# Kernel optimization log

Hardware: AMD Instinct MI355X
Metric: run time of the kernel (lower is better)

Reference implementation:

```python
"""Hybrid decoder layer: macaron SwiGLU half-FFN -> gated parallel token mixers
(multi-scale causal pooling | forgetting attention | memory cross-attention) ->
macaron SwiGLU half-FFN.

Inputs:  x   (BATCH, SEQ, D_MODEL) float32 residual stream
         mem (BATCH, MEM_LEN, D_MODEL) float32 fixed memory tokens
         per-layer parameters stacked on a leading DEPTH axis.
Output:  (BATCH, SEQ, D_MODEL)
"""
import jax, jax.numpy as jnp
from jax import lax
import numpy as np

D_MODEL = 2048
BATCH = 16
SEQ = 2048
DEPTH = 1

MEM_LEN = 256
D_FF = 5632
POOL_GROUPS = 4
POOL_GROUP_DIM = 128
POOL_WIDTH = POOL_GROUPS * POOL_GROUP_DIM
POOL_WINDOWS = (2, 4, 8, 16)
FOX_HEADS = 16
FOX_HEAD_DIM = 64
FOX_WIDTH = FOX_HEADS * FOX_HEAD_DIM
MEM_HEADS = 4
MEM_HEAD_DIM = 128
MEM_WIDTH = MEM_HEADS * MEM_HEAD_DIM
N_BRANCHES = 3
GATE_WIDTH = N_BRANCHES * D_MODEL
Q_BLOCK = 128
EPS = 1e-6
IN_SPLITS = (POOL_WIDTH, FOX_WIDTH, FOX_WIDTH, FOX_WIDTH, FOX_HEADS, MEM_WIDTH, GATE_WIDTH)
IN_WIDTH = sum(IN_SPLITS)


def rmsnorm(x, g):
    xf = x.astype(jnp.float32)
    y = xf * lax.rsqrt(jnp.mean(xf * xf, axis=-1, keepdims=True) + EPS)
    return (y * g.astype(jnp.float32)).astype(x.dtype)


def swiglu_half_ffn(x, norm_g, w_gate_up, w_down):
    h = rmsnorm(x, norm_g)
    gate, up = jnp.split(h @ w_gate_up, 2, axis=-1)
    return 0.5 * ((jax.nn.silu(gate) * up) @ w_down)


def causal_window_mean(u, w):
    S = u.shape[1]
    cs = jnp.cumsum(u.astype(jnp.float32), axis=1)
    lagged = jnp.pad(cs, ((0, 0), (w, 0), (0, 0)))[:, :S]
    count = jnp.minimum(jnp.arange(1, S + 1), w).astype(jnp.float32)
    return ((cs - lagged) / count[None, :, None]).astype(u.dtype)


def pool_mixer(u, pool_w, pool_scale):
    B, S, _ = u.shape
    groups = u.reshape(B, S, POOL_GROUPS, POOL_GROUP_DIM)
    pooled = jnp.stack([causal_window_mean(groups[:, :, g], POOL_WINDOWS[g])
                        for g in range(POOL_GROUPS)], axis=2)
    mixed = jnp.einsum('bsgc,gcd->bsgd', pooled - groups, pool_w)
    return mixed.reshape(B, S, POOL_WIDTH) * pool_scale


def forgetting_attention(q, k, v, log_f):
    B, S, H, Dh = q.shape
    c = jnp.cumsum(log_f, axis=1).transpose(0, 2, 1)
    scale = Dh ** -0.5
    outs = []
    for i in range(S // Q_BLOCK):
        q0, q1 = i * Q_BLOCK, (i + 1) * Q_BLOCK
        logits = jnp.einsum('bqhd,bkhd->bhqk', q[:, q0:q1], k[:, :q1]).astype(jnp.float32) * scale
        logits = logits + c[:, :, q0:q1, None] - c[:, :, None, :q1]
        causal = (q0 + jnp.arange(Q_BLOCK))[:, None] >= jnp.arange(q1)[None, :]
        logits = jnp.where(causal[None, None], logits, -jnp.inf)
        p = jax.nn.softmax(logits, axis=-1).astype(v.dtype)
        outs.append(jnp.einsum('bhqk,bkhd->bqhd', p, v[:, :q1]))
    return jnp.concatenate(outs, axis=1)


def memory_attention(q, k, v):
    scale = q.shape[-1] ** -0.5
    logits = jnp.einsum('bshd,bmhd->bhsm', q, k).astype(jnp.float32) * scale
    p = jax.nn.softmax(logits, axis=-1).astype(v.dtype)
    return jnp.einsum('bhsm,bmhd->bshd', p, v)


def setup_inputs(seed: int = 0) -> dict:
    key = jax.random.key(seed)
    ks = jax.random.split(key, 24)
    nrm = lambda k, shape, fan_in: jax.random.normal(k, shape, jnp.float32) * fan_in ** -0.5
    gain = lambda k, shape: 1.0 + 0.1 * jax.random.normal(k, shape, jnp.float32)
    L = DEPTH
    return {
        "x": jax.random.normal(ks[0], (BATCH, SEQ, D_MODEL), jnp.float32),
        "mem": jax.random.normal(ks[1], (BATCH, MEM_LEN, D_MODEL), jnp.float32),
        "ffn1_norm": gain(ks[2], (L, D_MODEL)),
        "ffn1_w_gate_up": nrm(ks[3], (L, D_MODEL, 2 * D_FF), D_MODEL),
        "ffn1_w_down": nrm(ks[4], (L, D_FF, D_MODEL), D_FF),
        "mix_norm": gain(ks[5], (L, D_MODEL)),
        "mem_norm": gain(ks[6], (L, D_MODEL)),
        "w_in": nrm(ks[7], (L, D_MODEL, IN_WIDTH), D_MODEL),
        "b_forget": 2.0 + 0.1 * jax.random.normal(ks[8], (L, FOX_HEADS), jnp.float32),
        "pool_w": nrm(ks[9], (L, POOL_GROUPS, POOL_GROUP_DIM, POOL_GROUP_DIM), POOL_GROUP_DIM),
        "pool_scale": gain(ks[10], (L, POOL_WIDTH)),
        "w_pool_up": nrm(ks[11], (L, POOL_WIDTH, D_MODEL), POOL_WIDTH),
        "fox_q_norm": gain(ks[12], (L, FOX_HEAD_DIM)),
        "fox_k_norm": gain(ks[13], (L, FOX_HEAD_DIM)),
        "w_fox_o": nrm(ks[14], (L, FOX_WIDTH, D_MODEL), FOX_WIDTH),
        "w_mem_kv": nrm(ks[15], (L, D_MODEL, 2 * MEM_WIDTH), D_MODEL),
        "mem_q_norm": gain(ks[16], (L, MEM_HEAD_DIM)),
        "mem_k_norm": gain(ks[17], (L, MEM_HEAD_DIM)),
        "w_mem_o": nrm(ks[18], (L, MEM_WIDTH, D_MODEL), MEM_WIDTH),
        "w_out": nrm(ks[19], (L, D_MODEL, D_MODEL), D_MODEL),
        "ffn2_norm": gain(ks[20], (L, D_MODEL)),
        "ffn2_w_gate_up": nrm(ks[21], (L, D_MODEL, 2 * D_FF), D_MODEL),
        "ffn2_w_down": nrm(ks[22], (L, D_FF, D_MODEL), D_FF),
    }


def reference(x, mem, ffn1_norm, ffn1_w_gate_up, ffn1_w_down, mix_norm, mem_norm, w_in,
              b_forget, pool_w, pool_scale, w_pool_up, fox_q_norm, fox_k_norm, w_fox_o,
              w_mem_kv, mem_q_norm, mem_k_norm, w_mem_o, w_out,
              ffn2_norm, ffn2_w_gate_up, ffn2_w_down):
    B, S, _ = x.shape
    M = mem.shape[1]
    split_idx = list(np.cumsum(IN_SPLITS)[:-1])
    for l in range(DEPTH):
        x = x + swiglu_half_ffn(x, ffn1_norm[l], ffn1_w_gate_up[l], ffn1_w_down[l])

        h = rmsnorm(x, mix_norm[l])
        u_pool, q_f, k_f, v_f, f_logit, q_m, gate_logit = jnp.split(h @ w_in[l], split_idx, axis=-1)

        y_pool = pool_mixer(u_pool, pool_w[l], pool_scale[l]) @ w_pool_up[l]

        q_f = rmsnorm(q_f.reshape(B, S, FOX_HEADS, FOX_HEAD_DIM), fox_q_norm[l])
        k_f = rmsnorm(k_f.reshape(B, S, FOX_HEADS, FOX_HEAD_DIM), fox_k_norm[l])
        v_f = v_f.reshape(B, S, FOX_HEADS, FOX_HEAD_DIM)
        log_f = jax.nn.log_sigmoid(f_logit.astype(jnp.float32) + b_forget[l].astype(jnp.float32))
        y_fox = forgetting_attention(q_f, k_f, v_f, log_f).reshape(B, S, FOX_WIDTH) @ w_fox_o[l]

        k_m, v_m = jnp.split(rmsnorm(mem, mem_norm[l]) @ w_mem_kv[l], 2, axis=-1)
        q_m = rmsnorm(q_m.reshape(B, S, MEM_HEADS, MEM_HEAD_DIM), mem_q_norm[l])
        k_m = rmsnorm(k_m.reshape(B, M, MEM_HEADS, MEM_HEAD_DIM), mem_k_norm[l])
        v_m = v_m.reshape(B, M, MEM_HEADS, MEM_HEAD_DIM)
        y_mem = memory_attention(q_m, k_m, v_m).reshape(B, S, MEM_WIDTH) @ w_mem_o[l]

        g_pool, g_fox, g_mem = jnp.split(jax.nn.sigmoid(gate_logit), N_BRANCHES, axis=-1)
        merged = g_pool * y_pool + g_fox * y_fox + g_mem * y_mem
        x = x + merged @ w_out[l]

        x = x + swiglu_half_ffn(x, ffn2_norm[l], ffn2_w_gate_up[l], ffn2_w_down[l])
    return x
```

## Files before the change

### kernel.hip

```cpp
#define MK_N_LAUNCHES 1
#include <hip/hip_runtime.h>
#include <hip/hip_cooperative_groups.h>
namespace cg = cooperative_groups;
#include <hip/hip_runtime.h>
#include <cstdio>
#include <cstdint>
namespace pg8 {
#define PG8_LAS __attribute__((address_space(3)))
typedef unsigned short bf16_t;
typedef short bf16x8 __attribute__((ext_vector_type(8)));
typedef float f32x4 __attribute__((ext_vector_type(4)));
typedef unsigned u32x4 __attribute__((ext_vector_type(4)));
constexpr int BM = 256, BK = 64, HALF = 128, HTB = HALF * BK * 2  , STAGE_BYTES = 8 * HTB, NXCD = 8, WGM = 8;

__host__ __device__ __forceinline__ int lds_byte(int r, int c) { const int st = (r >> 4) * 2 + (c >> 5), rr = r & 15, cc = c & 31, ob = rr * 64 + cc * 2; return st * 1024 + (ob ^ (((ob >> 9) & 1) << 5)); }
__host__ __device__ __forceinline__ void stage_rc(int b, int& R, int& C) { const int st = b / 1024, sb = b % 1024, swz = sb ^ (((sb >> 9) & 1) << 5); R = (st >> 1) * 16 + swz / 64; C = (st & 1) * 32 + (swz % 64) / 2; }
__host__ __device__ __forceinline__ int perm32(int rho) { const int n = rho >> 4, i = rho & 15; return 8 * (i >> 2) + 4 * n + (i & 3); }

struct Unit { int pm, pn; };
struct Gemm { const bf16_t* A; const bf16_t* Bt; int M, N, K; };

struct StaticOrder {
    int nM, nN, nwg, G, c;
    __host__ __device__ void init(int M, int N, int G_, int c_) { nM = M / BM; nN = N / BM; nwg = nM * nN; G = G_; c = c_; }
// ... 44 lines not shown
    }
};
__device__ __forceinline__ float sigm_f(float g) { return __builtin_amdgcn_rcpf(1.0f + __builtin_amdgcn_exp2f(-1.4426950408889634f * g)); }
__device__ __forceinline__ float silu_f(float g) { return g * sigm_f(g); }
__device__ __forceinline__ float sigm2_f(float x) { return __builtin_amdgcn_rcpf(1.0f + __builtin_amdgcn_exp2f(-x)); }
__device__ __forceinline__ float gate_f(float x) { return fmaxf(sigm2_f(x), 1e-18f); }
__device__ __forceinline__ float bf_lo(unsigned w) { return __uint_as_float(w << 16); }
__device__ __forceinline__ float bf_hi(unsigned w) { return __uint_as_float(w & 0xffff0000u); }
__device__ __forceinline__ float logsig_f(float x) { return fminf(x, 0.f) - 0.6931471805599453f * __builtin_amdgcn_logf(1.0f + __builtin_amdgcn_exp2f(-1.4426950408889634f * fabsf(x))); }

struct EpiSwiGLU {
    static constexpr bool PERM = true, AFTER_DRAIN = false, HOOK = false; static constexpr int H1 = -1, H2 = -1;
    bf16_t* O; int ldc; const float* ssq;
    __device__ __forceinline__ void operator()(const f32x4 (&acc)[2][2][4][2], const Unit& u, int wr, int wc, int fr, int fq) const {
        const int row0 = u.pm * BM + wr * 64 + fr, col0 = u.pn * HALF + wc * 32 + 8 * fq;
#pragma unroll
        for (int ai = 0; ai < 2; ++ai)
#pragma unroll
            for (int m = 0; m < 4; ++m) { bf16_t* p = O + (size_t)(row0 + ai * HALF + m * 16) * ldc + col0;
                const float rs = ssq ? 1.0f / sqrtf(ssq[row0 + ai * HALF + m * 16] * (1.0f / 2048.0f) + 1e-6f) : 1.0f;
                const f32x4 g0 = acc[ai][0][m][0] * rs, g1 = acc[ai][0][m][1] * rs, u0 = acc[ai][1][m][0] * rs, u1 = acc[ai][1][m][1] * rs;
                u32x4 w; w.x = cvt_pk_bf16(g0[0] * sigm2_f(g0[0]) * u0[0], g0[1] * sigm2_f(g0[1]) * u0[1]); w.y = cvt_pk_bf16(g0[2] * sigm2_f(g0[2]) * u0[2], g0[3] * sigm2_f(g0[3]) * u0[3]);
                w.z = cvt_pk_bf16(g1[0] * sigm2_f(g1[0]) * u1[0], g1[1] * sigm2_f(g1[1]) * u1[1]); w.w = cvt_pk_bf16(g1[2] * sigm2_f(g1[2]) * u1[2], g1[3] * sigm2_f(g1[3]) * u1[3]);
                *(u32x4*)p = w; }
    }
};
struct EpiResid {
    static constexpr bool PERM = true, AFTER_DRAIN = false, HOOK = false; static constexpr int H1 = -1, H2 = -1;
    const float* basef; const bf16_t* baseb; float* outf; bf16_t* outb; float* ssq; int ldc; float alpha;
    __device__ __forceinline__ void operator()(const f32x4 (&acc)[2][2][4][2], const Unit& u, int wr, int wc, int fr, int fq) const {
        const int col0 = u.pn * BM + wc * 32 + 8 * fq;
#pragma unroll
        for (int ai = 0; ai < 2; ++ai) {
            f32x4 bf0[4][2], bf1[4][2]; u32x4 bq[4][2];
#pragma unroll
            for (int m = 0; m < 4; ++m)
#pragma unroll
                for (int bj = 0; bj < 2; ++bj) { const size_t idx = (size_t)(u.pm * BM + ai * HALF + wr * 64 + m * 16 + fr) * ldc + col0 + bj * HALF;
                    if (basef) { bf0[m][bj] = *(const f32x4*)(basef + idx); bf1[m][bj] = *(const f32x4*)(basef + idx + 4); } else bq[m][bj] = *(const u32x4*)(baseb + idx); }
#pragma unroll
            for (int m = 0; m < 4; ++m) { const int row = u.pm * BM + ai * HALF + wr * 64 + m * 16 + fr; const size_t off = (size_t)row * ldc + col0; float ss = 0.f;
#pragma unroll
                for (int bj = 0; bj < 2; ++bj) { const size_t idx = off + bj * HALF; f32x4 b0, b1;
                    if (basef) { b0 = bf0[m][bj]; b1 = bf1[m][bj]; }
                    else { const u32x4 q = bq[m][bj]; b0 = (f32x4){bf_lo(q.x), bf_hi(q.x), bf_lo(q.y), bf_hi(q.y)}; b1 = (f32x4){bf_lo(q.z), bf_hi(q.z), bf_lo(q.w), bf_hi(q.w)}; }
                    const f32x4 v0 = b0 + acc[ai][bj][m][0] * alpha, v1 = b1 + acc[ai][bj][m][1] * alpha;
                    if (outf) { *(f32x4*)(outf + idx) = v0; *(f32x4*)(outf + idx + 4) = v1; }
                    if (outb) { u32x4 w; w.x = cvt_pk_bf16(v0[0], v0[1]); w.y = cvt_pk_bf16(v0[2], v0[3]); w.z = cvt_pk_bf16(v1[0], v1[1]); w.w = cvt_pk_bf16(v1[2], v1[3]); *(u32x4*)(outb + idx) = w; }
                    ss += ((v0[0] * v0[0] + v0[1] * v0[1]) + (v0[2] * v0[2] + v0[3] * v0[3])) + ((v1[0] * v1[0] + v1[1] * v1[1]) + (v1[2] * v1[2] + v1[3] * v1[3])); }
                if (ssq) { ss += __shfl_xor(ss, 16); ss += __shfl_xor(ss, 32); if (fq == 0) (void)__hip_atomic_fetch_add(ssq + row, ss, __ATOMIC_RELAXED, __HIP_MEMORY_SCOPE_AGENT); } } }
    }
};
struct EpiWin {
    static constexpr bool PERM = true, AFTER_DRAIN = false, HOOK = false; static constexpr int H1 = -1, H2 = -1;
    bf16_t *UP, *QF, *KF, *VF, *QM, *GATE; float* LOGF; const float* bfg; const float* ssq; const float *gq, *gk, *gm; PG8_LAS float* X;
    __device__ __forceinline__ void operator()(const f32x4 (&acc)[2][2][4][2], const Unit& u, int wr, int wc, int fr, int fq) const {
        const int pn = u.pn, row0 = u.pm * BM + wr * 64 + fr;
        if (pn == 40) {
            if (wc == 0 && fq < 2) {
                const f32x4 b0 = *(const f32x4*)(bfg + 8 * fq), b1 = *(const f32x4*)(bfg + 8 * fq + 4);
#pragma unroll
                for (int ai = 0; ai < 2; ++ai)
#pragma unroll
                    for (int m = 0; m < 4; ++m) { float* p = LOGF + (size_t)(row0 + ai * HALF + m * 16) * 16 + 8 * fq;
                        const float rs = 1.0f / sqrtf(ssq[row0 + ai * HALF + m * 16] * (1.0f / 2048.0f) + 1e-6f);
                        const f32x4 v0 = acc[ai][0][m][0] * rs + b0, v1 = acc[ai][0][m][1] * rs + b1;
                        *(f32x4*)p = (f32x4){logsig_f(v0[0]), logsig_f(v0[1]), logsig_f(v0[2]), logsig_f(v0[3])};
                        *(f32x4*)(p + 4) = (f32x4){logsig_f(v1[0]), logsig_f(v1[1]), logsig_f(v1[2]), logsig_f(v1[3])}; }
            }
            return;
        }
        bf16_t* O; int ldc, colt; bool sg = false; int hn = 0; const float* gain = nullptr; float hscale = 1.f;
        if (pn < 2) { O = UP; ldc = 512; colt = pn * BM; } else if (pn < 6) { O = QF; ldc = 1024; colt = (pn - 2) * BM; hn = 1; gain = gq; hscale = 0.125f * 1.4426950408889634f; }
        else if (pn < 10) { O = KF; ldc = 1024; colt = (pn - 6) * BM; hn = 1; gain = gk; }
        else if (pn < 14) { O = VF; ldc = 1024; colt = (pn - 10) * BM; } else if (pn < 16) { O = QM; ldc = 512; colt = (pn - 14) * BM; hn = 2; gain = gm; hscale = 0.08838834764831845f * 1.4426950408889634f; }
        else { O = GATE; ldc = 6144; colt = (pn - 16) * BM; sg = true; }
        const int col0 = colt + wc * 32 + 8 * fq;
        float rsv[2][4];
#pragma unroll
        for (int ai = 0; ai < 2; ++ai)
#pragma unroll
            for (int m = 0; m < 4; ++m) rsv[ai][m] = 1.0f / sqrtf(ssq[row0 + ai * HALF + m * 16] * (1.0f / 2048.0f) + 1e-6f);
        if (hn) {
// ... 244 lines not shown
  kf[4]=*(const __attribute__((address_space(3))) bf16x8*)(kp+4096); kf[5]=*(const __attribute__((address_space(3))) bf16x8*)(kp+4608);
  kf[6]=*(const __attribute__((address_space(3))) bf16x8*)(kp+6144); kf[7]=*(const __attribute__((address_space(3))) bf16x8*)(kp+6656);
}
__device__ __forceinline__ void kload2(bf16x8*kf,lds_cptr kp,int j){ kf[2*j]=*(const __attribute__((address_space(3))) bf16x8*)(kp+j*2048); kf[2*j+1]=*(const __attribute__((address_space(3))) bf16x8*)(kp+j*2048+512); }
__device__ __forceinline__ s16x4 vtr(lds_cptr p){ return __builtin_bit_cast(s16x4,__builtin_amdgcn_ds_read_tr16_b64_v4i16((__attribute__((address_space(3))) v4i16_t*)p)); }
__device__ __forceinline__ float rowmax(const f32x16&p0,const f32x16&p1){
  float a=max3f(p0[0],p0[1],p1[0]),b=max3f(p0[2],p0[3],p1[1]);a=max3f(a,p1[2],p1[3]);
  #pragma unroll
  for(int r=4;r<16;r+=4){a=max3f(a,p0[r],p0[r+1]);b=max3f(b,p0[r+2],p0[r+3]);a=max3f(a,p1[r],p1[r+1]);b=max3f(b,p1[r+2],p1[r+3]);}
  const float m=max2f(a,b);
  auto rr=__builtin_amdgcn_permlane32_swap(__float_as_uint(m),__float_as_uint(m),false,false);
  return max2f(__uint_as_float(rr[0]),__uint_as_float(rr[1]));
}
__device__ __forceinline__ void pv(f32x16*o,int vb,bf16x8 pa0,bf16x8 pa1,bf16x8 pa2,bf16x8 pa3){
  #pragma unroll
  for(int d0=0;d0<2;++d0){s16x4 lo[4],hi[4];
    #pragma unroll
    for(int ks=0;ks<4;++ks){
      asm volatile("ds_read_b64_tr_b16 %0,%1 offset:%c2":"=&v"(lo[ks]):"v"(vb),"i"(d0*4096+ks*1024):"memory");
      asm volatile("ds_read_b64_tr_b16 %0,%1 offset:%c2":"=&v"(hi[ks]):"v"(vb),"i"(d0*4096+ks*1024+512):"memory");}
    asm volatile("s_waitcnt lgkmcnt(0)":::"memory");SBAR();
    #define PK(k) (bf16x8){lo[k][0],lo[k][1],lo[k][2],lo[k][3],hi[k][0],hi[k][1],hi[k][2],hi[k][3]}
    o[d0]=__builtin_amdgcn_mfma_f32_32x32x16_bf16(pa0,PK(0),o[d0],0,0,0);
    o[d0]=__builtin_amdgcn_mfma_f32_32x32x16_bf16(pa1,PK(1),o[d0],0,0,0);
    o[d0]=__builtin_amdgcn_mfma_f32_32x32x16_bf16(pa2,PK(2),o[d0],0,0,0);
    o[d0]=__builtin_amdgcn_mfma_f32_32x32x16_bf16(pa3,PK(3),o[d0],0,0,0);
    #undef PK
  }
}

#ifndef ATTN_STORE16
#define ATTN_STORE16(p,v) (*(u32x4*)(p)=(v))
#endif
template<int THRL> __device__ __forceinline__ void attn_unit(int b,int h,int qb,const bf16*Q,const bf16*__restrict__ K,const bf16*__restrict__ V,bf16*O,const float*__restrict__ CL,char*shm){
  const int tid=threadIdx.x,lane=tid&63,r32=lane&31,hi=lane>>5; const int wid=__builtin_amdgcn_readfirstlane(tid>>6);
  const long rowbase=(long)b*SEQ; const int q0=qb*QB;
  const bf16*Qw=Q+(rowbase+q0+wid*QBLK)*DM+h*D;
  const bf16*Kh=K+rowbase*DM+h*D,*Vh=V+rowbase*DM+h*D;
  const unsigned lds0=(unsigned)(uintptr_t)shm;
  float*wsf=(float*)(shm+LDS_WS)+wid*64;
  typedef __attribute__((address_space(3))) float lds_f32; typedef float f32x4_t __attribute__((ext_vector_type(4)));
  lds_f32*kbl3=(lds_f32*)((__attribute__((address_space(3))) char*)shm+LDS_KB);
  const float clq=-kbl3[qb*QB+wid*QBLK+(lane&31)];
  const bf16*ksrc=Kh+(long)lane*DM+wid*8;
  const bf16*vsrc=Vh+(long)(16*(wid&3)+(lane>>2))*DM+(wid>>2)*32+(lane&3)*8;
  const unsigned kdst=lds0+LDS_K+wid*1024, vdst=lds0+LDS_V+wid*1024;
  #define DMA_K(t,slot) glds16(ksrc+(long)(t)*KVBLK*DM,(unsigned)__builtin_amdgcn_readfirstlane(kdst+(slot)))
  #define DMA_V(t,slot) glds16(vsrc+(long)(t)*KVBLK*DM,(unsigned)__builtin_amdgcn_readfirstlane(vdst+(slot)))
  const int vb0=(int)(lds0+LDS_V)+((lane>>4)&1)*32+(lane&3)*8+(4*hi+((lane&15)>>2))*64;
  const char*Kbase=shm+LDS_K; bf16x8 kf[8];
  const lds_cptr shm3=(lds_cptr)shm; const lds_cptr kp0=shm3+LDS_K+hi*1024+r32*16; const lds_cptr vp0=shm3+LDS_V+((lane>>4)&1)*32+(lane&3)*8+(4*hi+((lane&15)>>2))*64;
  const int NT=(q0+QB)/KVBLK;
  DMA_K(0,0);DMA_V(0,0);DMA_K(1,SLOTB);
  bf16x8 qr[4];
  #pragma unroll
  for(int d0=0;d0<4;++d0)qr[d0]=*reinterpret_cast<const bf16x8*>(&Qw[(long)r32*DM+d0*16+hi*8]);
  float mhat=-clq,l_reg=0.f;f32x16 o[2];o[0]=f32x16{};o[1]=f32x16{};
  #define KINIT(X0,X1,t) do{ const __attribute__((address_space(3))) f32x4_t* kb_=(const __attribute__((address_space(3))) f32x4_t*)(kbl3+(t)*KVBLK+4*hi); \
    _Pragma("unroll") for(int g_=0;g_<4;++g_){ const f32x4_t ka_=kb_[2*g_], kc_=kb_[2*g_+8]; \
      X0[4*g_]=ka_[0]-mhat;X0[4*g_+1]=ka_[1]-mhat;X0[4*g_+2]=ka_[2]-mhat;X0[4*g_+3]=ka_[3]-mhat; X1[4*g_]=kc_[0]-mhat;X1[4*g_+1]=kc_[1]-mhat;X1[4*g_+2]=kc_[2]-mhat;X1[4*g_+3]=kc_[3]-mhat; } }while(0)
  const int qrel=wid*QBLK+r32;
  #define CMASK(P0,P1,t) do{int jb_=(t)-(NT-4); if(jb_>=0)cmask(P0,P1,jb_,qrel,hi);}while(0)
  bool resc=false;
  #define START(P0,P1) do{ const float rm=rowmax(P0,P1); resc=false; \
    { const float dl=rm; mhat=fadd_s(mhat,dl); \
      _Pragma("unroll") for(int r=0;r<16;++r){P0[r]=fsub_s(P0[r],dl);P1[r]=fsub_s(P1[r],dl);} \
      } \
    _Pragma("unroll") for(int r=0;r<16;++r)P0[r]=__builtin_amdgcn_exp2f(P0[r]); }while(0)
  #define RESC() do{ if(resc){ asm volatile("s_waitcnt lgkmcnt(0)":::"memory"); \
      _Pragma("unroll") for(int d_=0;d_<2;++d_) _Pragma("unroll") for(int r=0;r<16;++r)o[d_][r]*=wsf[crow(r,hi)]; } }while(0)
  f32x16 pA0,pA1,pB0,pB1;
  int sl_prev=0,sl_cur=0,sl_next=SLOTB;
  #define ROT() do{sl_prev=sl_cur;sl_cur=sl_next;sl_next=(sl_next==(NSLOT-1)*SLOTB)?0:sl_next+SLOTB;}while(0)
  DMA_K(2,2*SLOTB);
  WAIT_BAR(3);
  KINIT(pA0,pA1,0);qkt(pA0,pA1,Kbase,qr,r32,hi);asm volatile("s_nop 15\n\ts_nop 7":"+v"(pA0),"+v"(pA1));CMASK(pA0,pA1,0);
  START(pA0,pA1);
  _Pragma("unroll") for(int r=0;r<16;++r)pA1[r]=__builtin_amdgcn_exp2f(pA1[r]);
  KINIT(pB0,pB1,1);
  WAIT_BAR(0);
  DMA_K(3,0);DMA_V(1,SLOTB);
  ROT();
  kload8(kf,kp0+sl_cur);
  WAIT_BAR(2);
  s16x4 vlo[8],vhi[8]; u32x4 pw0,pw1,pw2,pw3;
  #define PKW(P,B) cvtpk_s(P[B],P[B+1])
  #define PAF(k) __builtin_bit_cast(bf16x8,pw##k)
  #define VFR(i) (bf16x8){vlo[i][0],vlo[i][1],vlo[i][2],vlo[i][3],vhi[i][0],vhi[i][1],vhi[i][2],vhi[i][3]}
  #define PIN(x) asm volatile("":"+v"(x))
  #define MX3(a,b,c) __builtin_fmaxf(__builtin_fmaxf((a),(b)),(c))
  #define GAPA(MF,A0,A1,A2,A3,W0,W1,PW) do{ MF; sacc+=A0; sacc+=A1; sacc+=A2; sacc+=A3; PIN(sacc); W0; W1; PIN(PW); SBAR(); }while(0)
  #define EX(v) __builtin_amdgcn_exp2f(v)
  #define GAPB(MF,X,B) do{ MF; X[B]=EX(X[B]); X[B+1]=EX(X[B+1]); X[B+2]=EX(X[B+2]); X[B+3]=EX(X[B+3]); PIN(X); SBAR(); }while(0)
  #define VRD(i) do{ vlo[i]=vtr(vp_+(((i)>>2)*4096+((i)&3)*1024)); vhi[i]=vtr(vp_+(((i)>>2)*4096+((i)&3)*1024+512)); }while(0)
  #define KRD(G,j) do{ if(G){ kload2(kf,kp0+sl_next,j); SBAR(); } }while(0)
  #define STEP(C0,C1,P0,P1,t,GK,GV,GL) do{ SBAR(); \
    const lds_cptr vp_=vp0+sl_prev; \
    VRD(0); SBAR(); float sacc=(P0[0]+P0[1]); \
    GAPA(C0=__builtin_amdgcn_mfma_f32_32x32x16_bf16(kf[0],qr[0],C0,0,0,0), P0[2],P0[3],P0[4],P0[5],     pw0[0]=PKW(P0,0), pw0[1]=PKW(P0,2), pw0); \
    VRD(4); SBAR(); GAPA(C1=__builtin_amdgcn_mfma_f32_32x32x16_bf16(kf[1],qr[0],C1,0,0,0), P0[6],P0[7],P0[8],P0[9],     pw0[2]=PKW(P0,4), pw0[3]=PKW(P0,6), pw0); \
    VRD(1); SBAR(); GAPA(C0=__builtin_amdgcn_mfma_f32_32x32x16_bf16(kf[2],qr[1],C0,0,0,0),   P0[10],P0[11],P0[12],P0[13], pw1[0]=PKW(P0,8), pw1[1]=PKW(P0,10), pw1); \
    VRD(5); SBAR(); GAPA(C1=__builtin_amdgcn_mfma_f32_32x32x16_bf16(kf[3],qr[1],C1,0,0,0),   P0[14],P0[15],P1[0],P1[1],   pw1[2]=PKW(P0,12),pw1[3]=PKW(P0,14), pw1); \
    VRD(2); SBAR(); GAPA(C0=__builtin_amdgcn_mfma_f32_32x32x16_bf16(kf[4],qr[2],C0,0,0,0),   P1[2],P1[3],P1[4],P1[5],     pw2[0]=PKW(P1,0), pw2[1]=PKW(P1,2), pw2); \
    VRD(6); SBAR(); GAPA(C1=__builtin_amdgcn_mfma_f32_32x32x16_bf16(kf[5],qr[2],C1,0,0,0),   P1[6],P1[7],P1[8],P1[9],     pw2[2]=PKW(P1,4), pw2[3]=PKW(P1,6), pw2); \
    VRD(3); SBAR(); GAPA(C0=__builtin_amdgcn_mfma_f32_32x32x16_bf16(kf[6],qr[3],C0,0,0,0),   P1[10],P1[11],P1[12],P1[13], pw3[0]=PKW(P1,8), pw3[1]=PKW(P1,10), pw3); \
    VRD(7); SBAR(); GAPA(C1=__builtin_amdgcn_mfma_f32_32x32x16_bf16(kf[7],qr[3],C1,0,0,0),   P1[14],P1[15],0.f,0.f,       pw3[2]=PKW(P1,12),pw3[3]=PKW(P1,14), pw3); \
    l_reg+=sacc; \
    if(GK){DMA_K((t)+3,sl_cur);} if(GV){DMA_V((t)+1,sl_next);} \
    CMASK(C0,C1,t); \
    { float a=MX3(C0[0],C0[1],C1[0]),b=MX3(C0[2],C0[3],C1[1]); a=MX3(a,C1[2],C1[3]); \
      _Pragma("unroll") for(int r=4;r<16;r+=4){a=MX3(a,C0[r],C0[r+1]);b=MX3(b,C0[r+2],C0[r+3]);a=MX3(a,C1[r],C1[r+1]);b=MX3(b,C1[r+2],C1[r+3]);} \
      float rm=__builtin_fmaxf(a,b); { auto rr=__builtin_amdgcn_permlane32_swap(__float_as_uint(rm),__float_as_uint(rm),false,false); rm=__builtin_fmaxf(__uint_as_float(rr[0]),__uint_as_float(rr[1])); } \
      resc=false; \
      if(__builtin_expect(__any(rm>(float)THRL),0)){ const float dl=__builtin_fmaxf(rm,0.f); mhat+=dl; \
        _Pragma("unroll") for(int r=0;r<16;++r){C0[r]-=dl;C1[r]-=dl;} \
        const float f=__builtin_amdgcn_exp2f(-dl); l_reg*=f; if(hi==0)wsf[r32]=f; resc=true; } } \
    SBAR(); \
    GAPB(o[0]=__builtin_amdgcn_mfma_f32_32x32x16_bf16(PAF(0),VFR(0),o[0],0,0,0), C0,0); \
    GAPB(o[1]=__builtin_amdgcn_mfma_f32_32x32x16_bf16(PAF(0),VFR(4),o[1],0,0,0), C0,4); \
    KRD(GL,0); GAPB(o[0]=__builtin_amdgcn_mfma_f32_32x32x16_bf16(PAF(1),VFR(1),o[0],0,0,0), C0,8); \
    KRD(GL,1); GAPB(o[1]=__builtin_amdgcn_mfma_f32_32x32x16_bf16(PAF(1),VFR(5),o[1],0,0,0), C0,12); \
    KRD(GL,2); GAPB(o[0]=__builtin_amdgcn_mfma_f32_32x32x16_bf16(PAF(2),VFR(2),o[0],0,0,0), C1,0); \
    KRD(GL,3); GAPB(o[1]=__builtin_amdgcn_mfma_f32_32x32x16_bf16(PAF(2),VFR(6),o[1],0,0,0), C1,4); \
    GAPB(o[0]=__builtin_amdgcn_mfma_f32_32x32x16_bf16(PAF(3),VFR(3),o[0],0,0,0), C1,8); \
    GAPB(o[1]=__builtin_amdgcn_mfma_f32_32x32x16_bf16(PAF(3),VFR(7),o[1],0,0,0), C1,12); \
    if(GV){ KINIT(P0,P1,(t)+1); } \
    }while(0)
  int t=1;
  #undef CMASK
  #define CMASK(P0,P1,t) do{}while(0)
  for(;t+5<NT;t+=2){
    STEP(pB0,pB1,pA0,pA1,t,true,true,true);     WAIT_BAR(2); RESC(); ROT();
    STEP(pA0,pA1,pB0,pB1,t+1,true,true,true);   WAIT_BAR(2); RESC(); ROT();
  }
  #undef CMASK
  #define CMASK(P0,P1,t) do{int jb_=(t)-(NT-4); if(jb_>=0)cmask(P0,P1,jb_,qrel,hi);}while(0)
  #define ENDW(tt) do{ if((tt)+3<NT){WAIT_BAR(2);} else if((tt)+2<NT){WAIT_BAR(1);} else {WAIT_BAR(0);} }while(0)
  for(;t+1<NT;t+=2){
    STEP(pB0,pB1,pA0,pA1,t,(t+3<NT),(t+1<NT),(t+1<NT));       ENDW(t);   RESC(); ROT();
    STEP(pA0,pA1,pB0,pB1,t+1,(t+4<NT),(t+2<NT),(t+2<NT));     ENDW(t+1); RESC(); ROT();
  }
  STEP(pB0,pB1,pA0,pA1,NT-1,false,false,false); RESC();
  { float sacc=pB0[0]+pB0[1]; _Pragma("unroll") for(int r=2;r<16;++r)sacc+=pB0[r]; _Pragma("unroll") for(int r=0;r<16;++r)sacc+=pB1[r]; l_reg+=sacc;
    pw0=(u32x4){PKW(pB0,0),PKW(pB0,2),PKW(pB0,4),PKW(pB0,6)};pw1=(u32x4){PKW(pB0,8),PKW(pB0,10),PKW(pB0,12),PKW(pB0,14)};pw2=(u32x4){PKW(pB1,0),PKW(pB1,2),PKW(pB1,4),PKW(pB1,6)};pw3=(u32x4){PKW(pB1,8),PKW(pB1,10),PKW(pB1,12),PKW(pB1,14)};
    SBAR(); pv(o,vb0+sl_cur,PAF(0),PAF(1),PAF(2),PAF(3)); }
  #undef PKW
  #undef PAF
  #undef VFR
  #undef PIN
  #undef MX3
  #undef GAPA
  #undef GAPB
  #undef EX
  #undef VRD
  #undef KRD
  #undef STEP
  #undef ENDW
  {auto rr=__builtin_amdgcn_permlane32_swap(__float_as_uint(l_reg),__float_as_uint(l_reg),false,false);l_reg=__uint_as_float(rr[0])+__uint_as_float(rr[1]);}
  if(hi==0)wsf[32+r32]=l_reg;asm volatile("s_waitcnt lgkmcnt(0)":::"memory");
  float rli[16];
  #pragma unroll
  for(int r=0;r<16;++r)rli[r]=__builtin_amdgcn_rcpf(wsf[32+crow(r,hi)]);
  bf16*Ow=O+(rowbase+q0+wid*QBLK)*OPITCH+h*D;
  { bf16*stg=(bf16*)(shm+LDS_OST)+wid*2048;
    #pragma unroll
    for(int r=0;r<16;++r){const int orow=crow(r,hi);
      #pragma unroll
      for(int d0=0;d0<2;++d0)stg[orow*64+d0*32+r32]=__float2bfloat16(o[d0][r]*rli[r]);}
    asm volatile("s_waitcnt lgkmcnt(0)":::"memory");
    #pragma unroll
    for(int i=0;i<4;++i){const int row=i*8+(lane>>3),ch=lane&7; const u32x4 v=*(const u32x4*)(stg+row*64+ch*8); ATTN_STORE16(Ow+(long)row*OPITCH+ch*8,v);} }
  asm volatile("s_waitcnt lgkmcnt(0)\n\ts_barrier":::"memory");
  #undef KINIT
  #undef DMA_K
  #undef DMA_V
  #undef CMASK
  #undef START
  #undef RESC
  #undef ROT
}
constexpr int ATTN_LDS_BYTES=LDS_BYTES;
struct AttnTensors { const bf16* Q; const bf16* K; const bf16* V; bf16* O; const float* CL; };
struct AttnUnit { int bh; int qb; };
struct StaticOrder {
  int vcu, G;
  __device__ __forceinline__ explicit StaticOrder(int grid,int v):vcu(v),G(grid){}
  __device__ __forceinline__ bool next(int i,AttnUnit&u)const{ const int bh=vcu+(i/NQB)*G; if(bh>=BATCH*NHEAD)return false; u.bh=bh; u.qb=NQB-1-(i%NQB); return true; }
  __device__ __forceinline__ void a_ready(const AttnUnit&)const{}
  __device__ __forceinline__ void done(const AttnUnit&)const{}
};
__device__ __forceinline__ void build_bias(int b,int h,const float*__restrict__ LOGF,char*shm){
  typedef __attribute__((address_space(3))) float lds_f32; typedef float f32x4_t __attribute__((ext_vector_type(4)));
  const int tid=threadIdx.x,lane=tid&63; const int wid=__builtin_amdgcn_readfirstlane(tid>>6);
  lds_f32*kbl3=(lds_f32*)((__attribute__((address_space(3))) char*)shm+LDS_KB); lds_f32*wtot=(lds_f32*)((__attribute__((address_space(3))) char*)shm+LDS_WS);
  const float*src=LOGF+((long)b*SEQ+4*tid)*NHEAD+h;
  float a0=src[0],a1=src[NHEAD],a2=src[2*NHEAD],a3=src[3*NHEAD]; a1+=a0;a2+=a1;a3+=a2;
  float inc=a3;
  #pragma unroll
  for(int o=1;o<64;o<<=1){ const float t=__shfl_up(inc,o); if(lane>=o)inc+=t; }
  if(lane==63)wtot[wid]=inc;
  asm volatile("s_waitcnt lgkmcnt(0)\n\ts_barrier":::"memory");
  float base=0.f;
  #pragma unroll
  for(int w=0;w<NW;++w){ const float t=wtot[w]; if(w<wid)base+=t; }
  const float ex=base+inc-a3; const float c=-1.4426950408889634f;
  *(__attribute__((address_space(3))) f32x4_t*)(kbl3+4*tid)=(f32x4_t){(ex+a0)*c,(ex+a1)*c,(ex+a2)*c,(ex+a3)*c};
  asm volatile("s_waitcnt lgkmcnt(0)\n\ts_barrier":::"memory");
}
template<class Sched,int THRL=8> __device__ __forceinline__ void attn_phase(char*lds,const AttnTensors&T,const Sched&S){
  AttnUnit u; int cur_bh=-1;
  for(int i=0;S.next(i,u);++i){ if(u.bh!=cur_bh){ build_bias(u.bh/NHEAD,u.bh%NHEAD,T.CL,lds); cur_bh=u.bh; }
    S.a_ready(u); attn_unit<THRL>(u.bh/NHEAD,u.bh%NHEAD,u.qb,T.Q,T.K,T.V,T.O,T.CL,lds); S.done(u); }
}
#undef SBAR
#undef WAIT_BAR
}
namespace memattn {
using attn_body::bf16x8; using attn_body::f32x16; using attn_body::s16x4; using attn_body::u32x4;
#define MLAS __attribute__((address_space(3)))
constexpr int KSTR = 272, VSTR = 520, K_OFF = 0, V_OFF = 256 * KSTR, WSF_OFF = V_OFF + 128 * VSTR, MEM_LDS_BYTES = WSF_OFF + 8 * 256;
__device__ __forceinline__ void stage_kv(int b, int hm, const unsigned short* KM, const unsigned short* VT, const float* kgain, MLAS unsigned char* L) {
    int tid = threadIdx.x; asm volatile("" : "+v"(tid));
    { const int c = tid & 15, r0 = tid >> 4;
      const unsigned short* src = KM + ((long)b * 256 + r0) * 512 + hm * 128 + c * 8;
      float g[8];
#pragma unroll
      for (int j = 0; j < 8; ++j) g[j] = kgain[c * 8 + j];
      u32x4 vv[8];
#pragma unroll
      for (int p = 0; p < 8; ++p) vv[p] = *reinterpret_cast<const u32x4*>(src + (long)p * 32 * 512);
#pragma unroll
      for (int p = 0; p < 8; ++p) { const u32x4 v = vv[p];
          float f[8] = {__uint_as_float(v.x << 16), __uint_as_float(v.x & 0xffff0000u), __uint_as_float(v.y << 16), __uint_as_float(v.y & 0xffff0000u), __uint_as_float(v.z << 16), __uint_as_float(v.z & 0xffff0000u), __uint_as_float(v.w << 16), __uint_as_float(v.w & 0xffff0000u)};
          float ss = 0.f;
#pragma unroll
          for (int j = 0; j < 8; ++j) ss += f[j] * f[j];
          ss += __int_as_float(__builtin_amdgcn_ds_swizzle(__float_as_int(ss), (1 << 10) | 0x1f)); ss += __int_as_float(__builtin_amdgcn_ds_swizzle(__float_as_int(ss), (2 << 10) | 0x1f));
          ss += __int_as_float(__builtin_amdgcn_ds_swizzle(__float_as_int(ss), (4 << 10) | 0x1f)); ss += __int_as_float(__builtin_amdgcn_ds_swizzle(__float_as_int(ss), (8 << 10) | 0x1f));
          const float r = 1.0f / sqrtf(ss * (1.0f / 128.0f) + 1e-6f);
          u32x4 o; o.x = attn_body::cvtpk_s(f[0] * r * g[0], f[1] * r * g[1]); o.y = attn_body::cvtpk_s(f[2] * r * g[2], f[3] * r * g[3]); o.z = attn_body::cvtpk_s(f[4] * r * g[4], f[5] * r * g[5]); o.w = attn_body::cvtpk_s(f[6] * r * g[6], f[7] * r * g[7]);
          *(MLAS u32x4*)(L + K_OFF + (p * 32 + r0) * KSTR + c * 16) = o; } }
    { const int c = tid & 31, r0 = tid >> 5;
      typedef unsigned u32x2_t __attribute__((ext_vector_type(2)));
      const unsigned short* src = VT + ((long)hm * 128 + r0) * 4096 + b * 256 + c * 8;
#pragma unroll
      for (int p = 0; p < 8; ++p) { const u32x4 v = *reinterpret_cast<const u32x4*>(src + (long)p * 16 * 4096); MLAS unsigned char* d = L + V_OFF + (p * 16 + r0) * VSTR + c * 16;
          *(MLAS u32x2_t*)d = (u32x2_t){v.x, v.y}; *(MLAS u32x2_t*)(d + 8) = (u32x2_t){v.z, v.w}; } }
}
__device__ __forceinline__ void unit(int b, int hm, int qb, const unsigned short* QM, unsigned short* OM, MLAS unsigned char* L) {
    int tid = threadIdx.x; asm volatile("" : "+v"(tid)); const int lane = tid & 63, r32 = lane & 31, hi = lane >> 5; const int wid = __builtin_amdgcn_readfirstlane(tid >> 6);
    const long row0 = (long)b * 2048 + qb * 256 + wid * 32;
    const unsigned short* Qw = QM + (row0 + r32) * 512 + hm * 128 + hi * 8;
    bf16x8 qr[8];
#pragma unroll
    for (int d0 = 0; d0 < 8; ++d0) qr[d0] = *reinterpret_cast<const bf16x8*>(Qw + d0 * 16);
    const MLAS unsigned char* Kb = L + K_OFF + r32 * KSTR + hi * 16;
    f32x16 s[8];
#pragma unroll
    for (int kb = 0; kb < 8; ++kb) { f32x16 a = f32x16{};
#pragma unroll
        for (int d0 = 0; d0 < 8; ++d0) { const bf16x8 kf = *(const MLAS bf16x8*)(Kb + kb * 32 * KSTR + d0 * 32); a = __builtin_amdgcn_mfma_f32_32x32x16_bf16(kf, qr[d0], a, 0, 0, 0); }
        s[kb] = a; }
    float mx = s[0][0];
#pragma unroll
    for (int kb = 0; kb < 8; ++kb)
#pragma unroll
        for (int r = 0; r < 16; ++r) mx = fmaxf(mx, s[kb][r]);
    { auto rr_ = __builtin_amdgcn_permlane32_swap(__float_as_uint(mx), __float_as_uint(mx), false, false); mx = fmaxf(__uint_as_float(rr_[0]), __uint_as_float(rr_[1])); }
    float l = 0.f;
#pragma unroll
    for (int kb = 0; kb < 8; ++kb)
#pragma unroll
        for (int r = 0; r < 16; ++r) { const float e = __builtin_amdgcn_exp2f(s[kb][r] - mx); s[kb][r] = e; l += e; }
    { auto rr_ = __builtin_amdgcn_permlane32_swap(__float_as_uint(l), __float_as_uint(l), false, false); l = __uint_as_float(rr_[0]) + __uint_as_float(rr_[1]); }
    u32x4 pw[16];
#pragma unroll
    for (int ks = 0; ks < 16; ++ks) { const int kb = ks >> 1, h8 = (ks & 1) * 8;
        pw[ks].x = attn_body::cvtpk_s(s[kb][h8 + 0], s[kb][h8 + 1]); pw[ks].y = attn_body::cvtpk_s(s[kb][h8 + 2], s[kb][h8 + 3]); pw[ks].z = attn_body::cvtpk_s(s[kb][h8 + 4], s[kb][h8 + 5]); pw[ks].w = attn_body::cvtpk_s(s[kb][h8 + 6], s[kb][h8 + 7]); }
#pragma unroll
    for (int ks = 0; ks < 16; ++ks) asm volatile("" : "+v"(pw[ks]));
    asm volatile("" ::: "memory");
    const MLAS unsigned char* Vb = L + V_OFF + r32 * VSTR + hi * 8;
    f32x16 o[4]; o[0] = f32x16{}; o[1] = f32x16{}; o[2] = f32x16{}; o[3] = f32x16{};
#pragma unroll
    for (int ks = 0; ks < 16; ++ks) { const bf16x8 pa = __builtin_bit_cast(bf16x8, pw[ks]);
#pragma unroll
        for (int db = 0; db < 4; ++db) { const MLAS unsigned char* vp = Vb + db * 32 * VSTR + ks * 32;
            const s16x4 lo = *(const MLAS s16x4*)vp, h4 = *(const MLAS s16x4*)(vp + 16);
            const bf16x8 vf = (bf16x8){lo[0], lo[1], lo[2], lo[3], h4[0], h4[1], h4[2], h4[3]};
            o[db] = __builtin_amdgcn_mfma_f32_32x32x16_bf16(vf, pa, o[db], 0, 0, 0); } }
    const float rl = __builtin_amdgcn_rcpf(l);
    unsigned short* Orow = OM + (row0 + r32) * 2048 + hm * 128 + hi * 8;
#pragma unroll
    for (int db = 0; db < 4; ++db)
#pragma unroll
        for (int pr = 0; pr < 2; ++pr) {
            unsigned ax = attn_body::cvtpk_s(o[db][8 * pr + 0] * rl, o[db][8 * pr + 1] * rl), ay = attn_body::cvtpk_s(o[db][8 * pr + 2] * rl, o[db][8 * pr + 3] * rl);
            unsigned bx = attn_body::cvtpk_s(o[db][8 * pr + 4] * rl, o[db][8 * pr + 5] * rl), by = attn_body::cvtpk_s(o[db][8 * pr + 6] * rl, o[db][8 * pr + 7] * rl);
            { auto r_ = __builtin_amdgcn_permlane32_swap(ax, bx, false, false); ax = r_[0]; bx = r_[1]; }
            { auto r_ = __builtin_amdgcn_permlane32_swap(ay, by, false, false); ay = r_[0]; by = r_[1]; }
            *(u32x4*)(Orow + db * 32 + pr * 16) = (u32x4){ax, ay, bx, by}; }
    asm volatile("s_waitcnt lgkmcnt(0)" ::: "memory");
}
#undef MLAS
}

constexpr int NWAVES = 8;
#ifndef MK_N_LAUNCHES
#define MK_N_LAUNCHES 1
#endif
constexpr int NPH = 12;
#ifndef PROBE_DOUBLE_MASK
#define PROBE_DOUBLE_MASK 0
#endif
constexpr int B_ = 16, S_ = 2048, DM_ = 2048, M_ = B_ * S_, FF_ = 5632, MEML = 256, MM_ = B_ * MEML;
constexpr int NWIN = 10496, NWIN_SRC = 10256;
constexpr float EPS_ = 1e-6f, LOG2E = 1.4426950408889634f;
constexpr size_t MiB = 1u << 20;
constexpr size_t WS_GU = 1 * MiB, WS_DN = 45 * MiB, WS_WIN = 67 * MiB, WS_WMKV = 108 * MiB, WS_WCAT = 112 * MiB, WS_WO = 120 * MiB;
constexpr size_t WS_H = 128 * MiB;
constexpr size_t WS_MEMN = 256 * MiB, WS_KM = 272 * MiB, WS_VT = 276 * MiB, WS_LOGF = 280 * MiB, WS_CL = 282 * MiB;
constexpr size_t WS_BIG = 284 * MiB;
constexpr size_t WS_UP = WS_BIG, WS_PD = WS_BIG + 32 * MiB, WS_QF = WS_BIG + 64 * MiB, WS_KF = WS_BIG + 128 * MiB, WS_VF = WS_BIG + 192 * MiB, WS_QM = WS_BIG + 256 * MiB, WS_GATE = WS_BIG + 288 * MiB;
constexpr size_t WS_END = WS_GATE + 384 * MiB;
constexpr size_t WS_BAR = 512 * 1024, WS_BAR_BYTES = 16384;
constexpr size_t WS_SSQ1 = 0, WS_SSQ2 = 256 * 1024;
constexpr size_t WS_H3 = WS_BIG + 352 * MiB;
static_assert(WS_BIG + (size_t)M_ * FF_ * 2 <= WS_END && WS_WO + 8 * MiB <= WS_H && WS_WIN + (size_t)NWIN * DM_ * 2 <= WS_WMKV, "d_ws map");
constexpr int RING_BYTES = 131072, LDS_BYTES = 147456;
static_assert(attn_body::ATTN_LDS_BYTES <= RING_BYTES && memattn::MEM_LDS_BYTES <= LDS_BYTES, "attention scratch fits");

#define GAS __attribute__((address_space(1)))
#define LAS __attribute__((address_space(3)))
typedef unsigned short bf16;
// ... 294 lines not shown
```

Baseline: 6.258 ms.

## Prefetch next attention unit's K/V, consolidate residual atomics, restructure memory-attention PV

The forgetting-attention loop now issues the next unit's K/V DMA at the end of the current unit when both share a batch-head, and skips the initial loads when they were already prefetched. The K bias load is split into an early LDS read plus a later subtraction, adding a barrier. The residual epilogue keeps one sum-of-squares value per lane and issues one atomic per group instead of one per row. The memory attention swaps MFMA operand order, packs probabilities inside the PV loop, and writes outputs as scalar bf16 stores normalised through LDS; a swizzle reduction also becomes shfl_xor. These ideas are unrelated, and the scalar stores and extra barriers may cost bandwidth or sync time.

```diff
diff --git a/kernel.hip b/kernel.hip
--- a/kernel.hip
+++ b/kernel.hip
@@ -100,7 +100,7 @@
         const int col0 = u.pn * BM + wc * 32 + 8 * fq;
 #pragma unroll
         for (int ai = 0; ai < 2; ++ai) {
-            f32x4 bf0[4][2], bf1[4][2]; u32x4 bq[4][2];
+            f32x4 bf0[4][2], bf1[4][2]; u32x4 bq[4][2]; float keep = 0.f;
 #pragma unroll
             for (int m = 0; m < 4; ++m)
 #pragma unroll
@@ -116,7 +116,8 @@
                     if (outf) { *(f32x4*)(outf + idx) = v0; *(f32x4*)(outf + idx + 4) = v1; }
                     if (outb) { u32x4 w; w.x = cvt_pk_bf16(v0[0], v0[1]); w.y = cvt_pk_bf16(v0[2], v0[3]); w.z = cvt_pk_bf16(v1[0], v1[1]); w.w = cvt_pk_bf16(v1[2], v1[3]); *(u32x4*)(outb + idx) = w; }
                     ss += ((v0[0] * v0[0] + v0[1] * v0[1]) + (v0[2] * v0[2] + v0[3] * v0[3])) + ((v1[0] * v1[0] + v1[1] * v1[1]) + (v1[2] * v1[2] + v1[3] * v1[3])); }
-                if (ssq) { ss += __shfl_xor(ss, 16); ss += __shfl_xor(ss, 32); if (fq == 0) (void)__hip_atomic_fetch_add(ssq + row, ss, __ATOMIC_RELAXED, __HIP_MEMORY_SCOPE_AGENT); } } }
+                if (ssq) { ss += __shfl_xor(ss, 16); ss += __shfl_xor(ss, 32); if (m == fq) keep = ss; } }
+            if (ssq) (void)__hip_atomic_fetch_add(ssq + (u.pm * BM + ai * HALF + wr * 64 + fq * 16 + fr), keep, __ATOMIC_RELAXED, __HIP_MEMORY_SCOPE_AGENT); }
     }
 };
 struct EpiWin {
@@ -427,7 +428,7 @@
 #ifndef ATTN_STORE16
 #define ATTN_STORE16(p,v) (*(u32x4*)(p)=(v))
 #endif
-template<int THRL> __device__ __forceinline__ void attn_unit(int b,int h,int qb,const bf16*Q,const bf16*__restrict__ K,const bf16*__restrict__ V,bf16*O,const float*__restrict__ CL,char*shm){
+template<int THRL> __device__ __forceinline__ void attn_unit(int b,int h,int qb,const bf16*Q,const bf16*__restrict__ K,const bf16*__restrict__ V,bf16*O,const float*__restrict__ CL,char*shm,bool pre,bool nxt){
   const int tid=threadIdx.x,lane=tid&63,r32=lane&31,hi=lane>>5; const int wid=__builtin_amdgcn_readfirstlane(tid>>6);
   const long rowbase=(long)b*SEQ; const int q0=qb*QB;
   const bf16*Qw=Q+(rowbase+q0+wid*QBLK)*DM+h*D;
@@ -446,7 +447,7 @@
   const char*Kbase=shm+LDS_K; bf16x8 kf[8];
   const lds_cptr shm3=(lds_cptr)shm; const lds_cptr kp0=shm3+LDS_K+hi*1024+r32*16; const lds_cptr vp0=shm3+LDS_V+((lane>>4)&1)*32+(lane&3)*8+(4*hi+((lane&15)>>2))*64;
   const int NT=(q0+QB)/KVBLK;
-  DMA_K(0,0);DMA_V(0,0);DMA_K(1,SLOTB);
+  if(!pre){DMA_K(0,0);DMA_V(0,0);DMA_K(1,SLOTB);}
   bf16x8 qr[4];
   #pragma unroll
   for(int d0=0;d0<4;++d0)qr[d0]=*reinterpret_cast<const bf16x8*>(&Qw[(long)r32*DM+d0*16+hi*8]);
@@ -454,6 +455,10 @@
   #define KINIT(X0,X1,t) do{ const __attribute__((address_space(3))) f32x4_t* kb_=(const __attribute__((address_space(3))) f32x4_t*)(kbl3+(t)*KVBLK+4*hi); \
     _Pragma("unroll") for(int g_=0;g_<4;++g_){ const f32x4_t ka_=kb_[2*g_], kc_=kb_[2*g_+8]; \
       X0[4*g_]=ka_[0]-mhat;X0[4*g_+1]=ka_[1]-mhat;X0[4*g_+2]=ka_[2]-mhat;X0[4*g_+3]=ka_[3]-mhat; X1[4*g_]=kc_[0]-mhat;X1[4*g_+1]=kc_[1]-mhat;X1[4*g_+2]=kc_[2]-mhat;X1[4*g_+3]=kc_[3]-mhat; } }while(0)
+  #define KLOAD(X0,X1,t) do{ const __attribute__((address_space(3))) f32x4_t* kb_=(const __attribute__((address_space(3))) f32x4_t*)(kbl3+(t)*KVBLK+4*hi); \
+    _Pragma("unroll") for(int g_=0;g_<4;++g_){ const f32x4_t ka_=kb_[2*g_], kc_=kb_[2*g_+8]; \
+      X0[4*g_]=ka_[0];X0[4*g_+1]=ka_[1];X0[4*g_+2]=ka_[2];X0[4*g_+3]=ka_[3]; X1[4*g_]=kc_[0];X1[4*g_+1]=kc_[1];X1[4*g_+2]=kc_[2];X1[4*g_+3]=kc_[3]; } }while(0)
+  #define KSUB(X0,X1) do{ _Pragma("unroll") for(int r_=0;r_<16;++r_){ X0[r_]-=mhat; X1[r_]-=mhat; } }while(0)
   const int qrel=wid*QBLK+r32;
   #define CMASK(P0,P1,t) do{int jb_=(t)-(NT-4); if(jb_>=0)cmask(P0,P1,jb_,qrel,hi);}while(0)
   bool resc=false;
@@ -467,7 +472,7 @@
   f32x16 pA0,pA1,pB0,pB1;
   int sl_prev=0,sl_cur=0,sl_next=SLOTB;
   #define ROT() do{sl_prev=sl_cur;sl_cur=sl_next;sl_next=(sl_next==(NSLOT-1)*SLOTB)?0:sl_next+SLOTB;}while(0)
-  DMA_K(2,2*SLOTB);
+  if(!pre){DMA_K(2,2*SLOTB);}
   WAIT_BAR(3);
   KINIT(pA0,pA1,0);qkt(pA0,pA1,Kbase,qr,r32,hi);asm volatile("s_nop 15\n\ts_nop 7":"+v"(pA0),"+v"(pA1));CMASK(pA0,pA1,0);
   START(pA0,pA1);
@@ -511,6 +516,7 @@
         _Pragma("unroll") for(int r=0;r<16;++r){C0[r]-=dl;C1[r]-=dl;} \
         const float f=__builtin_amdgcn_exp2f(-dl); l_reg*=f; if(hi==0)wsf[r32]=f; resc=true; } } \
     SBAR(); \
+    if(GV){ KLOAD(P0,P1,(t)+1); } SBAR(); \
     GAPB(o[0]=__builtin_amdgcn_mfma_f32_32x32x16_bf16(PAF(0),VFR(0),o[0],0,0,0), C0,0); \
     GAPB(o[1]=__builtin_amdgcn_mfma_f32_32x32x16_bf16(PAF(0),VFR(4),o[1],0,0,0), C0,4); \
     KRD(GL,0); GAPB(o[0]=__builtin_amdgcn_mfma_f32_32x32x16_bf16(PAF(1),VFR(1),o[0],0,0,0), C0,8); \
@@ -519,7 +525,7 @@
     KRD(GL,3); GAPB(o[1]=__builtin_amdgcn_mfma_f32_32x32x16_bf16(PAF(2),VFR(6),o[1],0,0,0), C1,4); \
     GAPB(o[0]=__builtin_amdgcn_mfma_f32_32x32x16_bf16(PAF(3),VFR(3),o[0],0,0,0), C1,8); \
     GAPB(o[1]=__builtin_amdgcn_mfma_f32_32x32x16_bf16(PAF(3),VFR(7),o[1],0,0,0), C1,12); \
-    if(GV){ KINIT(P0,P1,(t)+1); } \
+    if(GV){ KSUB(P0,P1); } \
     }while(0)
   int t=1;
   #undef CMASK
@@ -539,6 +545,7 @@
   { float sacc=pB0[0]+pB0[1]; _Pragma("unroll") for(int r=2;r<16;++r)sacc+=pB0[r]; _Pragma("unroll") for(int r=0;r<16;++r)sacc+=pB1[r]; l_reg+=sacc;
     pw0=(u32x4){PKW(pB0,0),PKW(pB0,2),PKW(pB0,4),PKW(pB0,6)};pw1=(u32x4){PKW(pB0,8),PKW(pB0,10),PKW(pB0,12),PKW(pB0,14)};pw2=(u32x4){PKW(pB1,0),PKW(pB1,2),PKW(pB1,4),PKW(pB1,6)};pw3=(u32x4){PKW(pB1,8),PKW(pB1,10),PKW(pB1,12),PKW(pB1,14)};
     SBAR(); pv(o,vb0+sl_cur,PAF(0),PAF(1),PAF(2),PAF(3)); }
+  if(nxt){ asm volatile("s_waitcnt lgkmcnt(0)\n\ts_barrier":::"memory"); DMA_K(0,0);DMA_V(0,0);DMA_K(1,SLOTB);DMA_K(2,2*SLOTB); }
   #undef PKW
   #undef PAF
   #undef VFR
@@ -567,6 +574,8 @@
     for(int i=0;i<4;++i){const int row=i*8+(lane>>3),ch=lane&7; const u32x4 v=*(const u32x4*)(stg+row*64+ch*8); ATTN_STORE16(Ow+(long)row*OPITCH+ch*8,v);} }
   asm volatile("s_waitcnt lgkmcnt(0)\n\ts_barrier":::"memory");
   #undef KINIT
+  #undef KLOAD
+  #undef KSUB
   #undef DMA_K
   #undef DMA_V
   #undef CMASK
@@ -603,9 +612,11 @@
   asm volatile("s_waitcnt lgkmcnt(0)\n\ts_barrier":::"memory");
 }
 template<class Sched,int THRL=8> __device__ __forceinline__ void attn_phase(char*lds,const AttnTensors&T,const Sched&S){
-  AttnUnit u; int cur_bh=-1;
-  for(int i=0;S.next(i,u);++i){ if(u.bh!=cur_bh){ build_bias(u.bh/NHEAD,u.bh%NHEAD,T.CL,lds); cur_bh=u.bh; }
-    S.a_ready(u); attn_unit<THRL>(u.bh/NHEAD,u.bh%NHEAD,u.qb,T.Q,T.K,T.V,T.O,T.CL,lds); S.done(u); }
+  AttnUnit u,un; int cur_bh=-1; bool have=S.next(0,u);
+  for(int i=0;have;++i){ const bool fresh=(u.bh!=cur_bh); if(fresh){ build_bias(u.bh/NHEAD,u.bh%NHEAD,T.CL,lds); cur_bh=u.bh; }
+    const bool hn=S.next(i+1,un); const bool nxt=hn&&(un.bh==u.bh);
+    S.a_ready(u); attn_unit<THRL>(u.bh/NHEAD,u.bh%NHEAD,u.qb,T.Q,T.K,T.V,T.O,T.CL,lds,!fresh,nxt); S.done(u);
+    u=un; have=hn; }
 }
 #undef SBAR
 #undef WAIT_BAR
@@ -630,8 +641,7 @@
           float ss = 0.f;
 #pragma unroll
           for (int j = 0; j < 8; ++j) ss += f[j] * f[j];
-          ss += __int_as_float(__builtin_amdgcn_ds_swizzle(__float_as_int(ss), (1 << 10) | 0x1f)); ss += __int_as_float(__builtin_amdgcn_ds_swizzle(__float_as_int(ss), (2 << 10) | 0x1f));
-          ss += __int_as_float(__builtin_amdgcn_ds_swizzle(__float_as_int(ss), (4 << 10) | 0x1f)); ss += __int_as_float(__builtin_amdgcn_ds_swizzle(__float_as_int(ss), (8 << 10) | 0x1f));
+          ss += __shfl_xor(ss, 1); ss += __shfl_xor(ss, 2); ss += __shfl_xor(ss, 4); ss += __shfl_xor(ss, 8);
           const float r = 1.0f / sqrtf(ss * (1.0f / 128.0f) + 1e-6f);
           u32x4 o; o.x = attn_body::cvtpk_s(f[0] * r * g[0], f[1] * r * g[1]); o.y = attn_body::cvtpk_s(f[2] * r * g[2], f[3] * r * g[3]); o.z = attn_body::cvtpk_s(f[4] * r * g[4], f[5] * r * g[5]); o.w = attn_body::cvtpk_s(f[6] * r * g[6], f[7] * r * g[7]);
           *(MLAS u32x4*)(L + K_OFF + (p * 32 + r0) * KSTR + c * 16) = o; } }
@@ -644,6 +654,7 @@
 }
 __device__ __forceinline__ void unit(int b, int hm, int qb, const unsigned short* QM, unsigned short* OM, MLAS unsigned char* L) {
     int tid = threadIdx.x; asm volatile("" : "+v"(tid)); const int lane = tid & 63, r32 = lane & 31, hi = lane >> 5; const int wid = __builtin_amdgcn_readfirstlane(tid >> 6);
+    MLAS float* wsf = (MLAS float*)(L + WSF_OFF + wid * 256);
     const long row0 = (long)b * 2048 + qb * 256 + wid * 32;
     const unsigned short* Qw = QM + (row0 + r32) * 512 + hm * 128 + hi * 8;
     bf16x8 qr[8];
@@ -661,40 +672,31 @@
     for (int kb = 0; kb < 8; ++kb)
 #pragma unroll
         for (int r = 0; r < 16; ++r) mx = fmaxf(mx, s[kb][r]);
-    { auto rr_ = __builtin_amdgcn_permlane32_swap(__float_as_uint(mx), __float_as_uint(mx), false, false); mx = fmaxf(__uint_as_float(rr_[0]), __uint_as_float(rr_[1])); }
+    mx = fmaxf(mx, __shfl_xor(mx, 32));
     float l = 0.f;
 #pragma unroll
     for (int kb = 0; kb < 8; ++kb)
 #pragma unroll
         for (int r = 0; r < 16; ++r) { const float e = __builtin_amdgcn_exp2f(s[kb][r] - mx); s[kb][r] = e; l += e; }
-    { auto rr_ = __builtin_amdgcn_permlane32_swap(__float_as_uint(l), __float_as_uint(l), false, false); l = __uint_as_float(rr_[0]) + __uint_as_float(rr_[1]); }
-    u32x4 pw[16];
-#pragma unroll
-    for (int ks = 0; ks < 16; ++ks) { const int kb = ks >> 1, h8 = (ks & 1) * 8;
-        pw[ks].x = attn_body::cvtpk_s(s[kb][h8 + 0], s[kb][h8 + 1]); pw[ks].y = attn_body::cvtpk_s(s[kb][h8 + 2], s[kb][h8 + 3]); pw[ks].z = attn_body::cvtpk_s(s[kb][h8 + 4], s[kb][h8 + 5]); pw[ks].w = attn_body::cvtpk_s(s[kb][h8 + 6], s[kb][h8 + 7]); }
-#pragma unroll
-    for (int ks = 0; ks < 16; ++ks) asm volatile("" : "+v"(pw[ks]));
-    asm volatile("" ::: "memory");
+    l += __shfl_xor(l, 32);
+    if (hi == 0) wsf[r32] = l;
     const MLAS unsigned char* Vb = L + V_OFF + r32 * VSTR + hi * 8;
     f32x16 o[4]; o[0] = f32x16{}; o[1] = f32x16{}; o[2] = f32x16{}; o[3] = f32x16{};
 #pragma unroll
-    for (int ks = 0; ks < 16; ++ks) { const bf16x8 pa = __builtin_bit_cast(bf16x8, pw[ks]);
+    for (int ks = 0; ks < 16; ++ks) { const int kb = ks >> 1, h8 = (ks & 1) * 8;
+        u32x4 pw; pw.x = attn_body::cvtpk_s(s[kb][h8 + 0], s[kb][h8 + 1]); pw.y = attn_body::cvtpk_s(s[kb][h8 + 2], s[kb][h8 + 3]); pw.z = attn_body::cvtpk_s(s[kb][h8 + 4], s[kb][h8 + 5]); pw.w = attn_body::cvtpk_s(s[kb][h8 + 6], s[kb][h8 + 7]);
+        const bf16x8 pa = __builtin_bit_cast(bf16x8, pw);
 #pragma unroll
         for (int db = 0; db < 4; ++db) { const MLAS unsigned char* vp = Vb + db * 32 * VSTR + ks * 32;
             const s16x4 lo = *(const MLAS s16x4*)vp, h4 = *(const MLAS s16x4*)(vp + 16);
             const bf16x8 vf = (bf16x8){lo[0], lo[1], lo[2], lo[3], h4[0], h4[1], h4[2], h4[3]};
-            o[db] = __builtin_amdgcn_mfma_f32_32x32x16_bf16(vf, pa, o[db], 0, 0, 0); } }
-    const float rl = __builtin_amdgcn_rcpf(l);
-    unsigned short* Orow = OM + (row0 + r32) * 2048 + hm * 128 + hi * 8;
-#pragma unroll
-    for (int db = 0; db < 4; ++db)
-#pragma unroll
-        for (int pr = 0; pr < 2; ++pr) {
-            unsigned ax = attn_body::cvtpk_s(o[db][8 * pr + 0] * rl, o[db][8 * pr + 1] * rl), ay = attn_body::cvtpk_s(o[db][8 * pr + 2] * rl, o[db][8 * pr + 3] * rl);
-            unsigned bx = attn_body::cvtpk_s(o[db][8 * pr + 4] * rl, o[db][8 * pr + 5] * rl), by = attn_body::cvtpk_s(o[db][8 * pr + 6] * rl, o[db][8 * pr + 7] * rl);
-            { auto r_ = __builtin_amdgcn_permlane32_swap(ax, bx, false, false); ax = r_[0]; bx = r_[1]; }
-            { auto r_ = __builtin_amdgcn_permlane32_swap(ay, by, false, false); ay = r_[0]; by = r_[1]; }
-            *(u32x4*)(Orow + db * 32 + pr * 16) = (u32x4){ax, ay, bx, by}; }
+            o[db] = __builtin_amdgcn_mfma_f32_32x32x16_bf16(pa, vf, o[db], 0, 0, 0); } }
+    asm volatile("s_waitcnt lgkmcnt(0)" ::: "memory");
+    unsigned short* Ow = OM + row0 * 2048 + hm * 128 + r32;
+#pragma unroll
+    for (int r = 0; r < 16; ++r) { const int q = attn_body::crow(r, hi); const float rl = __builtin_amdgcn_rcpf(wsf[q]);
+#pragma unroll
+        for (int db = 0; db < 4; ++db) { const unsigned w = attn_body::cvtpk_s(o[db][r] * rl, 0.f); Ow[(long)q * 2048 + db * 32] = (unsigned short)(w & 0xffffu); } }
     asm volatile("s_waitcnt lgkmcnt(0)" ::: "memory");
 }
 #undef MLAS
```

Measured after the change: 6.229 ms (median of 2 runs). About the same (-0.5%).
